# Performance work log

Hardware: AMD Instinct MI355X
Metric: run time of the kernel (lower is better)

The kernel has to match this reference:

```python
"""Two layers of a hybrid chunk-causal streaming encoder, one inference step for two request groups.

Layer i uses token mixer (i mod 2): mixer A (even layers) is chunked multi-head attention over a
9-chunk key band with a learned clipped relative-position bias. Mixer B (odd layers) is a chunked
gMLP spatial-gating unit on 128-position blocks with a chunk-causal (64-granular) lower-triangular
position-mixing matrix per channel group. Every layer is followed by a gated ConvFFN (causal
depthwise conv of width 3 between up-projection and activation). Pre-RMSNorm, plain residuals,
final RMSNorm. CHUNK = 64.

Inputs:
  x_prompt        (BATCH, SEQ, D_MODEL)                            first frames of new streams, positions 0..SEQ-1
  x_sample        (DEC_BATCH, DEC_SEQ, D_MODEL)                    new frames, positions PAST_LEN..PAST_LEN+DEC_SEQ-1
  cache_a_k/v     (N_A, DEC_BATCH, min(512, PAST_LEN), N_HEADS, HEAD_DIM)  newest K/V rows readable by the band
  state_ffn_conv  (DEPTH, DEC_BATCH, 2, 2*D_FF)                    last 2 up-projected ConvFFN rows per layer
  followed by the weights.
Outputs (tuple):
  y_prompt        (BATCH, SEQ, D_MODEL)
  y_sample        (DEC_BATCH, DEC_SEQ, D_MODEL)
  new_k_prompt    (N_A, BATCH, min(512, SEQ), N_HEADS, HEAD_DIM)   band cache left by the prompt
  new_v_prompt    (N_A, BATCH, min(512, SEQ), N_HEADS, HEAD_DIM)
  new_k_sample    (N_A, DEC_BATCH, DEC_SEQ, N_HEADS, HEAD_DIM)     new K rows of the sample frames
  new_v_sample    (N_A, DEC_BATCH, DEC_SEQ, N_HEADS, HEAD_DIM)
  new_gmlp_v      (N_B, DEC_BATCH, DEC_SEQ, GMLP_WIDTH)            normalised v rows of the open 128-block
  new_conv_prompt (DEPTH, BATCH, 2, 2*D_FF)                        last 2 up-projected rows
  new_conv_sample (DEPTH, DEC_BATCH, 2, 2*D_FF)                    updated conv buffer
"""
import jax, jax.numpy as jnp
from jax import lax

D_MODEL = 1024
BATCH = 2
SEQ = 8192
DEPTH = 2
DEC_BATCH = 8
DEC_SEQ = 32
PAST_LEN = 2048

CHUNK = 64
N_MIXERS = 2
N_HEADS = 16
HEAD_DIM = D_MODEL // N_HEADS
PAST_CHUNKS = 8
REACH = PAST_CHUNKS * CHUNK
BAND = (PAST_CHUNKS + 1) * CHUNK
MAX_REL = 128
N_REL = 2 * MAX_REL + 1
MLP_BLOCK = 128
GMLP_WIDTH = D_MODEL
N_GROUPS = 16
GROUP_DIM = GMLP_WIDTH // N_GROUPS
D_FF = 2816
CONV_W = 3
N_A = (DEPTH + 1) // 2
N_B = DEPTH // 2
EPS = 1e-6
NEG = -1e30


def rms_norm(x, g):
    xf = x.astype(jnp.float32)
    y = xf * lax.rsqrt(jnp.mean(xf * xf, axis=-1, keepdims=True) + EPS)
    return (y * g.astype(jnp.float32)).astype(x.dtype)


def rel_bias(table, rel):
    idx = jnp.clip(rel, -MAX_REL, MAX_REL) + MAX_REL
    return table[:, idx].astype(jnp.float32)


def qkv_heads(h, w_qkv):
    B, T, _ = h.shape
    q, k, v = jnp.split(h @ w_qkv, 3, axis=-1)
    shp = (B, T, N_HEADS, HEAD_DIM)
    return q.reshape(shp), k.reshape(shp), v.reshape(shp)


def band_attn_prompt(h, w_qkv, table, w_o):
    B, S, _ = h.shape
    nc = S // CHUNK
    q, k, v = qkv_heads(h, w_qkv)
    pad = ((0, 0), (REACH, 0), (0, 0), (0, 0))
    kpad, vpad = jnp.pad(k, pad), jnp.pad(v, pad)
    rel = jnp.arange(CHUNK)[:, None] - jnp.arange(BAND)[None, :] + REACH
    bias = rel_bias(table, rel)
    scale = HEAD_DIM ** -0.5

    def one_chunk(c):
        start = c * CHUNK
        q_c = lax.dynamic_slice_in_dim(q, start, CHUNK, axis=1)
        k_c = lax.dynamic_slice_in_dim(kpad, start, BAND, axis=1)
        v_c = lax.dynamic_slice_in_dim(vpad, start, BAND, axis=1)
        s = jnp.einsum('bqhd,bkhd->bhqk', q_c, k_c).astype(jnp.float32) * scale + bias
        valid = (start - REACH + jnp.arange(BAND)) >= 0
        s = jnp.where(valid, s, NEG)
        p = jax.nn.softmax(s, axis=-1).astype(v.dtype)
        return jnp.einsum('bhqk,bkhd->bqhd', p, v_c)

    o = lax.map(one_chunk, jnp.arange(nc))
    o = jnp.moveaxis(o, 0, 1).reshape(B, S, D_MODEL)
    keep = min(REACH, S)
    return o @ w_o, k[:, S - keep:], v[:, S - keep:]


def band_attn_sample(h, cache_k, cache_v, w_qkv, table, w_o):
    B, T, _ = h.shape
    ca = cache_k.shape[1]
    q, k, v = qkv_heads(h, w_qkv)
    k_all = jnp.concatenate([cache_k.astype(k.dtype), k], axis=1)
    v_all = jnp.concatenate([cache_v.astype(v.dtype), v], axis=1)
    qpos = PAST_LEN + jnp.arange(T)
    kpos = jnp.concatenate([PAST_LEN - ca + jnp.arange(ca), PAST_LEN + jnp.arange(T)])
    bias = rel_bias(table, qpos[:, None] - kpos[None, :])
    s = jnp.einsum('bqhd,bkhd->bhqk', q, k_all).astype(jnp.float32) * (HEAD_DIM ** -0.5) + bias
    p = jax.nn.softmax(s, axis=-1).astype(v.dtype)
    o = jnp.einsum('bhqk,bkhd->bqhd', p, v_all).reshape(B, T, D_MODEL)
    return o @ w_o, k, v


def chunk_causal_mask(n):
    pos = jnp.arange(n)
    return (pos[None, :] // CHUNK) <= (pos[:, None] // CHUNK)


def gmlp_proj(h, w_in, v_gain):
    z = jax.nn.gelu(h @ w_in, approximate=False)
    u, v = jnp.split(z, 2, axis=-1)
    return u, rms_norm(v, v_gain)


def gmlp_prompt(h, w_in, v_gain, w_s, b_s, w_out):
    B, S, _ = h.shape
    nb = S // MLP_BLOCK
    u, v = gmlp_proj(h, w_in, v_gain)
    ws = jnp.where(chunk_causal_mask(MLP_BLOCK), w_s, 0.0)
    vb = v.reshape(B, nb, MLP_BLOCK, N_GROUPS, GROUP_DIM)
    mixed = jnp.einsum('gpq,bnqgd->bnpgd', ws.astype(v.dtype), vb) + b_s.T[None, None, :, :, None].astype(v.dtype)
    return (u * mixed.reshape(B, S, GMLP_WIDTH)) @ w_out


def gmlp_sample(h, w_in, v_gain, w_s, b_s, w_out):
    B, T, _ = h.shape
    u, v = gmlp_proj(h, w_in, v_gain)
    ws = jnp.where(chunk_causal_mask(MLP_BLOCK), w_s, 0.0)[:, :T, :T]
    vb = v.reshape(B, T, N_GROUPS, GROUP_DIM)
    mixed = jnp.einsum('gpq,bqgd->bpgd', ws.astype(v.dtype), vb) + b_s[:, :T].T[None, :, :, None].astype(v.dtype)
    return (u * mixed.reshape(B, T, GMLP_WIDTH)) @ w_out, v


def conv_ffn(h, hist, w_up, conv_w, conv_b, w_down):
    a = h @ w_up
    T = a.shape[1]
    full = jnp.concatenate([hist.astype(a.dtype), a], axis=1)
    c = conv_b.astype(a.dtype)
    for j in range(CONV_W):
        c = c + full[:, j:j + T] * conv_w[j].astype(a.dtype)
    gate, val = jnp.split(c, 2, axis=-1)
    return (jax.nn.silu(gate) * val) @ w_down, full[:, -(CONV_W - 1):]


def setup_inputs(seed: int = 0) -> dict:
    key = jax.random.key(seed)
    ks = jax.random.split(key, 24)
    nrm = lambda k, shp, s: jax.random.normal(k, shp, jnp.float32) * s
    ca = min(REACH, PAST_LEN)
    return {
        "x_prompt": nrm(ks[0], (BATCH, SEQ, D_MODEL), 1.0),
        "x_sample": nrm(ks[1], (DEC_BATCH, DEC_SEQ, D_MODEL), 1.0),
        "cache_a_k": nrm(ks[2], (N_A, DEC_BATCH, ca, N_HEADS, HEAD_DIM), 1.0),
        "cache_a_v": nrm(ks[3], (N_A, DEC_BATCH, ca, N_HEADS, HEAD_DIM), 1.0),
        "state_ffn_conv": nrm(ks[4], (DEPTH, DEC_BATCH, CONV_W - 1, 2 * D_FF), 1.0),
        "ln_mix": 1.0 + nrm(ks[5], (DEPTH, D_MODEL), 0.05),
        "ln_ffn": 1.0 + nrm(ks[6], (DEPTH, D_MODEL), 0.05),
        "ln_final": 1.0 + nrm(ks[7], (D_MODEL,), 0.05),
        "a_w_qkv": nrm(ks[8], (N_A, D_MODEL, 3 * D_MODEL), D_MODEL ** -0.5),
        "a_rel_bias": nrm(ks[9], (N_A, N_HEADS, N_REL), 0.5),
        "a_w_o": nrm(ks[10], (N_A, D_MODEL, D_MODEL), D_MODEL ** -0.5),
        "b_w_in": nrm(ks[11], (N_B, D_MODEL, 2 * GMLP_WIDTH), D_MODEL ** -0.5),
        "b_v_norm": 1.0 + nrm(ks[12], (N_B, GMLP_WIDTH), 0.05),
        "b_w_s": nrm(ks[13], (N_B, N_GROUPS, MLP_BLOCK, MLP_BLOCK), MLP_BLOCK ** -0.5),
        "b_bias_s": 1.0 + nrm(ks[14], (N_B, N_GROUPS, MLP_BLOCK), 0.1),
        "b_w_out": nrm(ks[15], (N_B, GMLP_WIDTH, D_MODEL), GMLP_WIDTH ** -0.5),
        "f_w_up": nrm(ks[16], (DEPTH, D_MODEL, 2 * D_FF), D_MODEL ** -0.5),
        "f_conv_w": nrm(ks[17], (DEPTH, CONV_W, 2 * D_FF), CONV_W ** -0.5),
        "f_conv_b": nrm(ks[18], (DEPTH, 2 * D_FF), 0.02),
        "f_w_down": nrm(ks[19], (DEPTH, D_FF, D_MODEL), D_FF ** -0.5),
    }


def reference(x_prompt, x_sample, cache_a_k, cache_a_v, state_ffn_conv,
              ln_mix, ln_ffn, ln_final,
              a_w_qkv, a_rel_bias, a_w_o,
              b_w_in, b_v_norm, b_w_s, b_bias_s, b_w_out,
              f_w_up, f_conv_w, f_conv_b, f_w_down):
    xp, xs = x_prompt, x_sample
    kp_l, vp_l, ks_l, vs_l, gv_l, cp_l, cs_l = [], [], [], [], [], [], []
    for i in range(DEPTH):
        j = i // N_MIXERS
        hp = rms_norm(xp, ln_mix[i])
        hs = rms_norm(xs, ln_mix[i])
        if i % N_MIXERS == 0:
            op, kp, vp = band_attn_prompt(hp, a_w_qkv[j], a_rel_bias[j], a_w_o[j])
            os_, kn, vn = band_attn_sample(hs, cache_a_k[j], cache_a_v[j], a_w_qkv[j], a_rel_bias[j], a_w_o[j])
            kp_l.append(kp); vp_l.append(vp); ks_l.append(kn); vs_l.append(vn)
        else:
            op = gmlp_prompt(hp, b_w_in[j], b_v_norm[j], b_w_s[j], b_bias_s[j], b_w_out[j])
            os_, gv = gmlp_sample(hs, b_w_in[j], b_v_norm[j], b_w_s[j], b_bias_s[j], b_w_out[j])
            gv_l.append(gv)
        xp = xp + op
        xs = xs + os_
        hp = rms_norm(xp, ln_ffn[i])
        hs = rms_norm(xs, ln_ffn[i])
        zero_hist = jnp.zeros((xp.shape[0], CONV_W - 1, 2 * D_FF), xp.dtype)
        fp, cp = conv_ffn(hp, zero_hist, f_w_up[i], f_conv_w[i], f_conv_b[i], f_w_down[i])
        fs, cs = conv_ffn(hs, state_ffn_conv[i], f_w_up[i], f_conv_w[i], f_conv_b[i], f_w_down[i])
        cp_l.append(cp); cs_l.append(cs)
        xp = xp + fp
        xs = xs + fs
    y_prompt = rms_norm(xp, ln_final)
    y_sample = rms_norm(xs, ln_final)
    return (y_prompt, y_sample, jnp.stack(kp_l), jnp.stack(vp_l), jnp.stack(ks_l), jnp.stack(vs_l),
            jnp.stack(gv_l), jnp.stack(cp_l), jnp.stack(cs_l))
```

## Files before the change

kernel.hip:

```cpp
#include <hip/hip_runtime.h>
#include <cstdio>
#include <cstdint>

#define LAS __attribute__((address_space(3)))
typedef unsigned short bf16_t;
typedef short bf16x8 __attribute__((ext_vector_type(8)));
typedef short s16x4 __attribute__((ext_vector_type(4)));
typedef float f32x2 __attribute__((ext_vector_type(2)));
typedef float f32x4 __attribute__((ext_vector_type(4)));
typedef float f32x16 __attribute__((ext_vector_type(16)));
typedef unsigned u32x2 __attribute__((ext_vector_type(2)));
typedef unsigned u32x4 __attribute__((ext_vector_type(4)));

constexpr int D = 1024, SEQ = 8192, NB = 2, MP = NB * SEQ, DB = 8, DT = 32, MS = DB * DT, MT = MP + MS;
constexpr int NH = 16, HD = 64, FF = 2816, FF2 = 5632, CA = 512, NREL = 257;
constexpr float EPS = 1e-6f, LOG2E = 1.4426950408889634f, C2 = 0.125f * LOG2E;
constexpr int NWAVES = 8, NTHR = 512;

constexpr size_t MiB = 1u << 20;
constexpr size_t WS_CTL = 0;
constexpr size_t WS_WQKV = 1 * MiB, WS_WO = 7 * MiB, WS_WIN = 9 * MiB, WS_WOUT = 13 * MiB, WS_WUP = 15 * MiB, WS_WDN = 37 * MiB;
constexpr size_t WUP_L = (size_t)FF2 * D * 2, WDN_L = (size_t)D * FF * 2;
constexpr size_t WS_XB = 48 * MiB + 65536;
constexpr size_t WS_Q = 82 * MiB, WS_K = 116 * MiB, WS_V = 150 * MiB;
constexpr size_t WS_G = 82 * MiB;
constexpr size_t WS_CK = 184 * MiB, WS_CV = 192 * MiB;
constexpr size_t WS_SSQ = 200 * MiB;
constexpr size_t WS_SSQV = 201 * MiB;
constexpr size_t WS_SSQS = 202 * MiB;
constexpr size_t WS_SSQVS = 202 * MiB + 65536;
constexpr size_t WS_OB = 204 * MiB;
constexpr size_t WS_END = 238 * MiB;

constexpr size_t O_YP = 0, O_YS = O_YP + (size_t)MP * D, O_KP = O_YS + (size_t)MS * D, O_VP = O_KP + (size_t)NB * CA * D, O_KS = O_VP + (size_t)NB * CA * D,
                 O_VS = O_KS + (size_t)MS * D, O_GV = O_VS + (size_t)MS * D, O_CP = O_GV + (size_t)MS * D, O_CS = O_CP + (size_t)2 * NB * 2 * FF2, O_END = O_CS + (size_t)2 * DB * 2 * FF2;

constexpr int RING_BYTES = 131072;
constexpr int L_XBUF = 131072, L_RSTAB = 139264, L_PTAB = 140288;
constexpr int L_MISC = 144384;
constexpr int LDS_BYTES = 155648;

__device__ __forceinline__ unsigned cvt_pk_bf16(float lo, float hi) { unsigned r; asm volatile("v_cvt_pk_bf16_f32 %0, %1, %2" : "=v"(r) : "v"(lo), "v"(hi)); return r; }
__device__ __forceinline__ float bf2f(unsigned h) { return __uint_as_float(h << 16); }
__device__ __forceinline__ int crow(int r, int hi) { return (r & 3) + 8 * (r >> 2) + 4 * hi; }
#define LDS_WAIT() asm volatile("s_waitcnt lgkmcnt(0)" ::: "memory")
#define VM_WAIT() asm volatile("s_waitcnt vmcnt(0)" ::: "memory")
#define RAW_BAR() do { asm volatile("s_waitcnt lgkmcnt(0)" ::: "memory"); __builtin_amdgcn_s_barrier(); asm volatile("" ::: "memory"); } while (0)
__device__ __forceinline__ float wave_sum(float v) {
#pragma unroll
    for (int o = 1; o < 64; o <<= 1) v += __shfl_xor(v, o);
    return v;
}
__device__ __forceinline__ f32x2 gelu_pk(f32x2 v) {
    const f32x2 av = __builtin_elementwise_abs(v), d = av * 0.2316418882f + 1.0f;
    f32x2 t; t.x = __builtin_amdgcn_rcpf(d.x); t.y = __builtin_amdgcn_rcpf(d.y);
    f32x2 q = t * 0.5307027145f + (-0.7265760135f); q = q * t + 0.7107068705f; q = q * t + (-0.142248368f); q = q * t + 0.127414796f; q = q * t;
    const f32x2 s = (v * v) * (-0.72134752044f);
    f32x2 e; e.x = __builtin_amdgcn_exp2f(s.x); e.y = __builtin_amdgcn_exp2f(s.y);
    const f32x2 m = v * (q * e), r = v - m;
    f32x2 o; o.x = v.x < 0.f ? m.x : r.x; o.y = v.y < 0.f ? m.y : r.y; return o;
}
__device__ __forceinline__ float gelu1(float x) { f32x2 r = gelu_pk((f32x2){x, x}); return r.x; }
__device__ __forceinline__ float silu1(float x) { return x * __builtin_amdgcn_rcpf(1.0f + __builtin_amdgcn_exp2f(-x * LOG2E)); }

namespace pg8 {
constexpr int BM = 256, BK = 64, HALF = 128, HTB = HALF * BK * 2, NXCD = 8, WGM = 8;
__host__ __device__ __forceinline__ int lds_byte(int r, int c) { const int st = (r >> 4) * 2 + (c >> 5), rr = r & 15, cc = c & 31, ob = rr * 64 + cc * 2; return st * 1024 + (ob ^ (((ob >> 9) & 1) << 5)); }
__host__ __device__ __forceinline__ void stage_rc(int b, int& R, int& C) { const int st = b / 1024, sb = b % 1024, swz = sb ^ (((sb >> 9) & 1) << 5); R = (st >> 1) * 16 + swz / 64; C = (st & 1) * 32 + (swz % 64) / 2; }
__host__ __device__ __forceinline__ int perm32(int rho) { const int n = rho >> 4, i = rho & 15; return 8 * (i >> 2) + 4 * n + (i & 3); }

struct Unit { int pm, pn, arow; };
struct Gemm { const bf16_t* A; const bf16_t* Bt; int K; };

struct StaticOrder {
    int nM, nN, nwg, G, c, up;
    __device__ void init(int nM_, int nN_, int G_, int c_, int up_) { nM = nM_; nN = nN_; nwg = nM * nN; G = G_; c = c_; up = up_; }
    __device__ bool next(int i, Unit& u) const {
        const long L = (long)i * G + c; if (L >= nwg) return false;
        int wgid = (int)L; { const int q = nwg / NXCD, r = nwg % NXCD, xcd = wgid % NXCD, off = wgid / NXCD; wgid = (xcd < r ? xcd * (q + 1) : r * (q + 1) + (xcd - r) * q) + off; }
        const int nig = WGM * nN, gid = wgid / nig, fm = gid * WGM, gsz = (nM - fm) < WGM ? (nM - fm) : WGM;
        u.pm = fm + ((wgid % nig) % gsz); u.pn = (wgid % nig) / gsz;
        u.arow = up ? ((u.pm / 33) * SEQ + 254 * (u.pm % 33) - 2) : u.pm * BM;
        return true;
    }
};

template <class Epi, class Sched>
__device__ __forceinline__ void gemm_phase(LAS unsigned char* lds, const Gemm g, const Sched& S, const Epi& E, const int tid) {
    const int wid = __builtin_amdgcn_readfirstlane(tid >> 6), lane = tid & 63, wr = wid >> 2, wc = wid & 3, fr = lane & 15, fq = lane >> 4;
    const int K = g.K, nt = K / BK;
    unsigned voffA[2], voffB[2];
#pragma unroll
    for (int i = 0; i < 2; ++i) { int R, C; stage_rc(tid * 16 + i * 8192, R, C); const int Rb = Epi::PERM ? ((R & ~31) + perm32(R & 31)) : R;
        voffA[i] = (unsigned)(R * K + C) * 2u; voffB[i] = (unsigned)(Rb * K + C) * 2u; }
    const size_t kstep = (size_t)(BK * 2);
    const size_t hstep = (size_t)HALF * K * 2;
    const size_t tstep = 2 * hstep;
    const size_t rstep = (size_t)K * 2;
    const unsigned ldsw = (unsigned)wid * 1024u;
    const int aoff = lds_byte(wr * 64 + fr, fq * 8), boff = lds_byte(wc * 32 + fr, fq * 8);
#define PG8_SA(b, h) (((b) * 2 + (h)) * HTB)
#define PG8_SB(b, h) ((4 + (b) * 2 + (h)) * HTB)
#define PG8_STAGE(bufoff, gbase, voff) do { _Pragma("unroll") for (int _i = 0; _i < 2; ++_i) \
        __builtin_amdgcn_global_load_lds((const unsigned*)((const char*)(gbase) + (voff)[_i]), (LAS unsigned*)(lds + (bufoff) + ldsw + _i * 8192), 16, 0, 0); } while (0)
#define PG8_LDA(dst, b, h) do { _Pragma("unroll") for (int m = 0; m < 4; ++m) _Pragma("unroll") for (int k = 0; k < 2; ++k) dst[m][k] = *(const LAS bf16x8*)(lds + PG8_SA(b, h) + aoff + m * 2048 + k * 1024); } while (0)
#define PG8_LDB(dst, b, h) do { _Pragma("unroll") for (int n = 0; n < 2; ++n) _Pragma("unroll") for (int k = 0; k < 2; ++k) dst[n][k] = *(const LAS bf16x8*)(lds + PG8_SB(b, h) + boff + n * 2048 + k * 1024); } while (0)
#define PG8_MMA(ai, bj, At, Bt) do { __builtin_amdgcn_s_setprio(1); _Pragma("unroll") for (int m = 0; m < 4; ++m) _Pragma("unroll") for (int n = 0; n < 2; ++n) _Pragma("unroll") for (int k = 0; k < 2; ++k) \
        acc[ai][bj][m][n] = __builtin_amdgcn_mfma_f32_16x16x32_bf16(Bt[n][k], At[m][k], acc[ai][bj][m][n], 0, 0, 0); __builtin_amdgcn_s_setprio(0); } while (0)
#define PG8_WAIT_V(n) asm volatile("s_waitcnt vmcnt(" #n ")" ::: "memory")
#define PG8_WAIT_L(n) asm volatile("s_waitcnt lgkmcnt(" #n ")" ::: "memory")
#define PG8_BAR __builtin_amdgcn_s_barrier()
#define PG8_SCHED __builtin_amdgcn_sched_barrier(0)
    Unit cur, nxt; int ui = 0;
    if (!S.next(0, cur)) return;
    f32x4 acc[2][2][4][2];
#pragma unroll
    for (int a = 0; a < 2; ++a)
#pragma unroll
        for (int b = 0; b < 2; ++b)
#pragma unroll
            for (int m = 0; m < 4; ++m)
#pragma unroll
                for (int n = 0; n < 2; ++n) acc[a][b][m][n] = (f32x4){0.f, 0.f, 0.f, 0.f};
    bf16x8 At[4][2], B0[2][2], B1[2][2];
    const char* cA = (const char*)g.A + (ptrdiff_t)cur.arow * (ptrdiff_t)rstep; const char* cB = (const char*)g.Bt + (size_t)cur.pn * tstep;
    PG8_STAGE(PG8_SB(0, 0), cB, voffB); PG8_STAGE(PG8_SB(0, 1), cB + hstep, voffB); PG8_STAGE(PG8_SA(0, 0), cA, voffA); PG8_STAGE(PG8_SA(0, 1), cA + hstep, voffA);
    if (wr == 1) PG8_BAR;
    PG8_WAIT_V(2); PG8_BAR;
    PG8_STAGE(PG8_SB(1, 0), cB + kstep, voffB); PG8_STAGE(PG8_SA(1, 0), cA + kstep, voffA); PG8_STAGE(PG8_SB(1, 1), cB + hstep + kstep, voffB);
    PG8_WAIT_V(6); PG8_BAR;
    for (;;) {
        const bool has_next = S.next(ui + 1, nxt);
        const char* nA = has_next ? (const char*)g.A + (ptrdiff_t)nxt.arow * (ptrdiff_t)rstep : cA; const char* nB = has_next ? (const char*)g.Bt + (size_t)nxt.pn * tstep : cB;
        for (int t = 0; t < nt; t += 2) {
            const bool last = (t == nt - 2);
            const char* a1 = cA + (size_t)(t + 1) * kstep;
            const char* a2 = last ? nA : cA + (size_t)(t + 2) * kstep; const char* b2 = last ? nB : cB + (size_t)(t + 2) * kstep;
            const char* a3 = a2 + kstep; const char* b3 = b2 + kstep;
            PG8_LDB(B0, 0, 0); PG8_LDB(B1, 0, 1); PG8_SCHED; PG8_LDA(At, 0, 0); PG8_STAGE(PG8_SA(1, 1), a1 + hstep, voffA);
            PG8_WAIT_V(8); PG8_WAIT_L(0); PG8_BAR; PG8_MMA(0, 0, At, B0); PG8_MMA(0, 1, At, B1); PG8_BAR; PG8_SCHED;
            PG8_LDA(At, 0, 1); PG8_STAGE(PG8_SB(0, 0), b2, voffB); PG8_STAGE(PG8_SB(0, 1), b2 + hstep, voffB); PG8_STAGE(PG8_SA(0, 0), a2, voffA);
            PG8_WAIT_V(8); PG8_WAIT_L(0); PG8_BAR; PG8_MMA(1, 0, At, B0); PG8_MMA(1, 1, At, B1); PG8_BAR; PG8_SCHED;
            PG8_LDB(B0, 1, 0); PG8_LDB(B1, 1, 1); PG8_SCHED; PG8_LDA(At, 1, 0); PG8_STAGE(PG8_SA(0, 1), a2 + hstep, voffA);
            PG8_WAIT_V(8); PG8_WAIT_L(0); PG8_BAR; PG8_MMA(0, 0, At, B0); PG8_MMA(0, 1, At, B1); PG8_BAR; PG8_SCHED;
            PG8_LDA(At, 1, 1); PG8_STAGE(PG8_SB(1, 0), b3, voffB); PG8_STAGE(PG8_SB(1, 1), b3 + hstep, voffB); PG8_STAGE(PG8_SA(1, 0), a3, voffA);
            PG8_WAIT_V(8); PG8_WAIT_L(0); PG8_BAR; PG8_MMA(1, 0, At, B0); PG8_MMA(1, 1, At, B1); PG8_BAR; PG8_SCHED;
        }
        if (wr == 0) PG8_BAR;
        E(acc, cur, wr, wc, fr, fq, lds, tid);
        if (!has_next) break;
#pragma unroll
        for (int a = 0; a < 2; ++a)
#pragma unroll
            for (int b = 0; b < 2; ++b)
#pragma unroll
                for (int m = 0; m < 4; ++m)
#pragma unroll
                    for (int n = 0; n < 2; ++n) acc[a][b][m][n] = (f32x4){0.f, 0.f, 0.f, 0.f};
        cur = nxt; cA = nA; cB = nB; ++ui;
        if (wr == 1) PG8_BAR;
    }
    PG8_WAIT_V(0);
    PG8_BAR;
#undef PG8_SA
#undef PG8_SB
#undef PG8_STAGE
#undef PG8_LDA
#undef PG8_LDB
#undef PG8_MMA
#undef PG8_WAIT_V
#undef PG8_WAIT_L
#undef PG8_BAR
#undef PG8_SCHED
}
}

typedef f32x4 AccT[2][2][4][2];

__device__ __forceinline__ void rs_table(LAS unsigned char* lds, const float* ssq, int tok0, int tid) {
    LAS float* rst = (LAS float*)(lds + L_RSTAB);
    if (tid < 256) { int tok = tok0 + tid; tok = tok < 0 ? 0 : (tok >= MT ? MT - 1 : tok);
        const float s = (ssq[tok] + ssq[MT + tok]) + (ssq[2 * MT + tok] + ssq[3 * MT + tok]); rst[tid] = 1.0f / sqrtf(s * (1.0f / D) + EPS); }
    RAW_BAR();
}

struct EpiQKV {
    static constexpr bool PERM = true;
    bf16_t* O; size_t split_stride; const float* ssq; float* okp; float* ovp;
    __device__ __forceinline__ void operator()(const AccT& acc, const pg8::Unit& u, int wr, int wc, int fr, int fq, LAS unsigned char* lds, int tid) const {
        rs_table(lds, ssq, u.pm * 256, tid);
        const LAS float* rst = (const LAS float*)(lds + L_RSTAB);
        const int t = u.pn >> 2, colt = (u.pn & 3) * 256; bf16_t* base = O + (size_t)t * split_stride; const float sc = (t == 0) ? C2 : 1.0f;
        const bool side = (t >= 1) && ((u.pm & 31) >= 30);
        float* sp = (t == 1 ? okp : ovp) + ((size_t)((u.pm >> 5) * CA + (u.pm & 1) * 256)) * D;
        const int col0 = colt + wc * 32 + 8 * fq;
#pragma unroll
        for (int ai = 0; ai < 2; ++ai)
#pragma unroll
            for (int m = 0; m < 4; ++m) { const int r = ai * 128 + wr * 64 + m * 16 + fr; const float rs = rst[r] * sc; bf16_t* rowp = base + (size_t)(u.pm * 256 + r) * D + col0;
#pragma unroll
                for (int bj = 0; bj < 2; ++bj) { const f32x4 v0 = acc[ai][bj][m][0] * rs, v1 = acc[ai][bj][m][1] * rs;
                    u32x4 w; w.x = cvt_pk_bf16(v0[0], v0[1]); w.y = cvt_pk_bf16(v0[2], v0[3]); w.z = cvt_pk_bf16(v1[0], v1[1]); w.w = cvt_pk_bf16(v1[2], v1[3]);
                    *(u32x4*)(rowp + bj * 128) = w;
                    if (side) { float* s = sp + (size_t)r * D + col0 + bj * 128; *(f32x4*)s = v0; *(f32x4*)(s + 4) = v1; } } }
    }
};

struct EpiRes {
    static constexpr bool PERM = false;
    bf16_t* xb; float* ssq;
    __device__ __forceinline__ void operator()(const AccT& acc, const pg8::Unit& u, int wr, int wc, int fr, int fq, LAS unsigned char* lds, int tid) const {
        LAS float* P = (LAS float*)(lds + L_PTAB);
        const int col0 = u.pn * 256 + wc * 32 + 4 * fq;
#pragma unroll
        for (int ai = 0; ai < 2; ++ai)
#pragma unroll
            for (int m = 0; m < 4; ++m) { const int r = ai * 128 + wr * 64 + m * 16 + fr; const size_t off = (size_t)(u.pm * 256 + r) * D + col0; float s = 0.f;
                u32x2 bb[2][2];
#pragma unroll
                for (int bj = 0; bj < 2; ++bj)
#pragma unroll
                    for (int n = 0; n < 2; ++n) bb[bj][n] = *(const u32x2*)(xb + off + bj * 128 + n * 16);
#pragma unroll
                for (int bj = 0; bj < 2; ++bj)
#pragma unroll
                    for (int n = 0; n < 2; ++n) { const f32x4 a4 = acc[ai][bj][m][n]; const u32x2 b2 = bb[bj][n];
                        const float v0 = bf2f(b2.x & 0xffffu) + a4[0], v1 = bf2f(b2.x >> 16) + a4[1], v2 = bf2f(b2.y & 0xffffu) + a4[2], v3 = bf2f(b2.y >> 16) + a4[3];
                        s += (v0 * v0 + v1 * v1) + (v2 * v2 + v3 * v3);
                        u32x2 w; w.x = cvt_pk_bf16(v0, v1); w.y = cvt_pk_bf16(v2, v3); *(u32x2*)(xb + off + bj * 128 + n * 16) = w; }
                s += __shfl_xor(s, 16); s += __shfl_xor(s, 32);
                if (fq == 0) P[r * 4 + wc] = s; }
        RAW_BAR();
        if (tid < 256) { const f32x4 p = *(const LAS f32x4*)(P + tid * 4); ssq[(size_t)u.pn * MT + u.pm * 256 + tid] = (p[0] + p[1]) + (p[2] + p[3]); }
    }
};

struct EpiIn {
    static constexpr bool PERM = true;
    bf16_t* O; size_t split_stride; const float* ssq; float* ssqv;
    __device__ __forceinline__ void operator()(const AccT& acc, const pg8::Unit& u, int wr, int wc, int fr, int fq, LAS unsigned char* lds, int tid) const {
        rs_table(lds, ssq, u.pm * 256, tid);
        const LAS float* rst = (const LAS float*)(lds + L_RSTAB); LAS float* P = (LAS float*)(lds + L_PTAB);
        const int t = u.pn >> 2, colt = (u.pn & 3) * 256; bf16_t* base = O + (size_t)t * split_stride;
        const int col0 = colt + wc * 32 + 8 * fq;
#pragma unroll
        for (int ai = 0; ai < 2; ++ai)
#pragma unroll
            for (int m = 0; m < 4; ++m) { const int r = ai * 128 + wr * 64 + m * 16 + fr; const float rs = rst[r]; bf16_t* rowp = base + (size_t)(u.pm * 256 + r) * D + col0; float s = 0.f;
#pragma unroll
                for (int bj = 0; bj < 2; ++bj) { const f32x4 x0 = acc[ai][bj][m][0] * rs, x1 = acc[ai][bj][m][1] * rs;
                    const f32x2 a = gelu_pk((f32x2){x0[0], x0[1]}), b = gelu_pk((f32x2){x0[2], x0[3]}), c = gelu_pk((f32x2){x1[0], x1[1]}), d = gelu_pk((f32x2){x1[2], x1[3]});
                    s += (a.x * a.x + a.y * a.y) + (b.x * b.x + b.y * b.y) + (c.x * c.x + c.y * c.y) + (d.x * d.x + d.y * d.y);
                    u32x4 w; w.x = cvt_pk_bf16(a.x, a.y); w.y = cvt_pk_bf16(b.x, b.y); w.z = cvt_pk_bf16(c.x, c.y); w.w = cvt_pk_bf16(d.x, d.y);
                    *(u32x4*)(rowp + bj * 128) = w; }
                if (t == 1) { s += __shfl_xor(s, 16); s += __shfl_xor(s, 32); if (fq == 0) P[r * 4 + wc] = s; } }
        if (t == 1) { RAW_BAR();
            if (tid < 256) { const f32x4 p = *(const LAS f32x4*)(P + tid * 4); ssqv[(size_t)(u.pn & 3) * MT + u.pm * 256 + tid] = (p[0] + p[1]) + (p[2] + p[3]); } }
    }
};

__device__ __forceinline__ float dpp_shr1(float v) { return __builtin_bit_cast(float, __builtin_amdgcn_update_dpp(0, __builtin_bit_cast(int, v), 0x111, 0xf, 0xf, true)); }
__device__ __forceinline__ float dpp_shr2(float v) { return __builtin_bit_cast(float, __builtin_amdgcn_update_dpp(0, __builtin_bit_cast(int, v), 0x112, 0xf, 0xf, true)); }
__device__ __forceinline__ float dpp_shl15(float v) { return __builtin_bit_cast(float, __builtin_amdgcn_update_dpp(0, __builtin_bit_cast(int, v), 0x10f, 0xf, 0xf, true)); }
__device__ __forceinline__ float dpp_shl14(float v) { return __builtin_bit_cast(float, __builtin_amdgcn_update_dpp(0, __builtin_bit_cast(int, v), 0x10e, 0xf, 0xf, true)); }

struct EpiUp {
    static constexpr bool PERM = true;
    bf16_t* G; const float* ssq; const float* cw; const float* cb; float* ocp;
    __device__ __forceinline__ void operator()(AccT& acc, const pg8::Unit& u, int wr, int wc, int fr, int fq, LAS unsigned char* lds, int tid) const {
        const int b = u.pm / 33, j = u.pm % 33, tok0 = u.arow;
        rs_table(lds, ssq, tok0, tid);
        const LAS float* rst = (const LAS float*)(lds + L_RSTAB); LAS float* xbuf = (LAS float*)(lds + L_XBUF);
#pragma unroll
        for (int ai = 0; ai < 2; ++ai)
#pragma unroll
            for (int m = 0; m < 4; ++m) { const float rs = rst[ai * 128 + wr * 64 + m * 16 + fr];
#pragma unroll
                for (int bj = 0; bj < 2; ++bj)
#pragma unroll
                    for (int n = 0; n < 2; ++n) acc[ai][bj][m][n] *= rs; }
        if (j == 0 && wr == 0 && fr < 2) {
#pragma unroll
            for (int bj = 0; bj < 2; ++bj)
#pragma unroll
                for (int n = 0; n < 2; ++n) acc[0][bj][0][n] = (f32x4){0.f, 0.f, 0.f, 0.f}; }
        const int cl = wc * 32 + 8 * fq;
        if (j == 32 && wr == 1 && fr < 2) {
#pragma unroll
            for (int bj = 0; bj < 2; ++bj)
#pragma unroll
                for (int n = 0; n < 2; ++n) *(f32x4*)(ocp + (size_t)(b * 2 + fr) * FF2 + bj * FF + u.pn * 128 + cl + 4 * n) = acc[0][bj][0][n]; }
        if (fr >= 14) {
#pragma unroll
            for (int ai = 0; ai < 2; ++ai)
#pragma unroll
                for (int bj = 0; bj < 2; ++bj)
#pragma unroll
                    for (int n = 0; n < 2; ++n) *(LAS f32x4*)(xbuf + ((2 * ai + wr) * 2 + (fr - 14)) * 256 + bj * 128 + cl + 4 * n) = acc[ai][bj][3][n]; }
        RAW_BAR();
        const int bend = (b + 1) * SEQ;
#pragma unroll
        for (int n = 0; n < 2; ++n) {
            f32x4 w0[2], w1[2], w2[2], cbv[2];
#pragma unroll
            for (int bj = 0; bj < 2; ++bj) { const int oc = bj * FF + u.pn * 128 + cl + 4 * n;
                w0[bj] = *(const f32x4*)(cw + oc); w1[bj] = *(const f32x4*)(cw + FF2 + oc); w2[bj] = *(const f32x4*)(cw + 2 * FF2 + oc); cbv[bj] = *(const f32x4*)(cb + oc); }
#pragma unroll
            for (int ai = 0; ai < 2; ++ai) {
                const int ps = (2 * ai + wr + 3) & 3;
#pragma unroll
                for (int m = 3; m >= 0; --m) {
                    f32x4 c[2];
#pragma unroll
                    for (int bj = 0; bj < 2; ++bj) {
                        const f32x4 cur = acc[ai][bj][m][n];
                        f32x4 prv; if (m > 0) prv = acc[ai][bj][m - 1][n]; else prv = *(const LAS f32x4*)(xbuf + (ps * 2 + (fr & 1)) * 256 + bj * 128 + cl + 4 * n);
                        f32x4 o;
#pragma unroll
                        for (int e = 0; e < 4; ++e) { float v = cbv[bj][e] + w2[bj][e] * cur[e];
                            v += w1[bj][e] * (dpp_shr1(cur[e]) + dpp_shl15(prv[e]));
                            v += w0[bj][e] * (dpp_shr2(cur[e]) + dpp_shl14(prv[e])); o[e] = v; }
                        c[bj] = o; }
                    const int tr = ai * 128 + wr * 64 + m * 16 + fr, tok = tok0 + tr;
                    if (tr >= 2 && tok < bend) {
                        u32x2 w;
                        w.x = cvt_pk_bf16(silu1(c[0][0]) * c[1][0], silu1(c[0][1]) * c[1][1]); w.y = cvt_pk_bf16(silu1(c[0][2]) * c[1][2], silu1(c[0][3]) * c[1][3]);
                        *(u32x2*)(G + (size_t)tok * FF + u.pn * 128 + cl + 4 * n) = w; }
                }
            }
        }
    }
};

constexpr int L_SPART = 0, L_SC = 32768, L_SRS = 40960;
template <int K, class BRow>
__device__ __forceinline__ void stask_mm(LAS unsigned char* lds, const bf16_t* A, int arow0, const bf16_t* Bt, BRow brow, const int tid) {
    const int lane = tid & 63, r32 = lane & 31, hi = lane >> 5, w = tid >> 6;
    constexpr int KW = K / 8, NK = KW / 16;
    const bf16_t* ap = A + (size_t)(arow0 + r32) * K + w * KW + hi * 8;
    const bf16_t* bp = Bt + (size_t)brow(r32) * K + w * KW + hi * 8;
    f32x16 acc;
#pragma unroll
    for (int r = 0; r < 16; ++r) acc[r] = 0.f;
#pragma unroll 11
    for (int ks = 0; ks < NK; ++ks) { const bf16x8 a = *(const bf16x8*)(ap + ks * 16), b = *(const bf16x8*)(bp + ks * 16); acc = __builtin_amdgcn_mfma_f32_32x32x16_bf16(a, b, acc, 0, 0, 0); }
    LAS float* part = (LAS float*)(lds + L_SPART) + w * 1024;
#pragma unroll
    for (int r = 0; r < 16; ++r) part[crow(r, hi) * 32 + r32] = acc[r];
    __syncthreads();
    LAS float* C = (LAS float*)(lds + L_SC); const LAS float* P0 = (const LAS float*)(lds + L_SPART);
#pragma unroll
    for (int i = 0; i < 2; ++i) { const int e = tid + i * 512; float s = 0.f;
#pragma unroll
        for (int ww = 0; ww < 8; ++ww) s += P0[ww * 1024 + e];
        C[(e >> 5) * 33 + (e & 31)] = s; }
    __syncthreads();
}
__device__ __forceinline__ void srs_table(LAS unsigned char* lds, const float* ssqs, int mt, int tid) {
    const int row = tid >> 4, jj = tid & 15; float s = ssqs[(size_t)jj * MS + mt * 32 + row] + ssqs[(size_t)(jj + 16) * MS + mt * 32 + row];
    s += __shfl_xor(s, 1); s += __shfl_xor(s, 2); s += __shfl_xor(s, 4); s += __shfl_xor(s, 8);
    if (jj == 0) ((LAS float*)(lds + L_SRS))[row] = 1.0f / sqrtf(s * (1.0f / D) + EPS);
}

namespace att {
constexpr int NS = 6, SLOTB = 8192;
constexpr int L_K = 0, L_V = NS * SLOTB, L_OST = 2 * NS * SLOTB, L_BIAS = 131072, L_WSF = 132352;
#define SBAR() __builtin_amdgcn_sched_barrier(0)
__device__ __forceinline__ void glds16(const void* gsrc, unsigned lds_dst) { unsigned keep;
    asm volatile("s_mov_b32 %0, m0\n\ts_mov_b32 m0, %2\n\ts_nop 0\n\tglobal_load_lds_dwordx4 %1, off\n\ts_mov_b32 m0, %0" : "=&s"(keep) : "v"(gsrc), "s"(lds_dst) : "memory"); }
#define WAIT_BAR(N) asm volatile("s_waitcnt vmcnt(" #N ") lgkmcnt(0)\n\ts_barrier" ::: "memory")

struct State { float m, l; f32x16 o[2]; };

__device__ __forceinline__ void tile(State& st, const bf16x8 (&qr)[4], unsigned kslot, unsigned vslot, float cinit, bool near, int base, bool mask1, const LAS float* tab, LAS float* wsf, int r32, int hi, int lane) {
    f32x16 p0, p1;
    { const LAS char* kb = (const LAS char*)(uintptr_t)kslot + hi * 1024 + r32 * 16;
        f32x16 ci;
// ... 323 lines not shown
#pragma unroll
            for (int jj = 0; jj < 4; ++jj) { const f32x4 v = ((const f32x4*)src)[lane + 64 * jj]; u32x2 w; w.x = cvt_pk_bf16(v[0], v[1]); w.y = cvt_pk_bf16(v[2], v[3]); ((u32x2*)dst)[lane + 64 * jj] = w; } }
    }
    GRID_BAR();

    PH(1) { PHASE_VARS
        for (int task = vcu; task < DB * 96; task += G) { const int mt = task / 96, nt = task % 96;
            srs_table(lds, SSQS, mt, tid);
            stask_mm<D>(lds, XB, MP + 32 * mt, Wqkv_t, [&](int jn) { return 32 * nt + jn; }, tid);
            const LAS float* C = (const LAS float*)(lds + L_SC); const LAS float* rs = (const LAS float*)(lds + L_SRS);
            const int row = tid >> 4, c0 = (tid & 15) * 2, n = 32 * nt + c0, t = n >> 10, nn = n & 1023; const float r_ = rs[row];
            const float v0 = C[row * 33 + c0] * r_, v1 = C[row * 33 + c0 + 1] * r_; const float sc = t == 0 ? C2 : 1.0f;
            bf16_t* dst = (t == 0 ? QB : (t == 1 ? KB : VB)) + (size_t)(MP + 32 * mt + row) * D + nn; *(unsigned*)dst = cvt_pk_bf16(v0 * sc, v1 * sc);
            if (t >= 1) { float* o = out + (t == 1 ? O_KS : O_VS) + (size_t)(32 * mt + row) * D + nn; *(f32x2*)o = (f32x2){v0, v1}; }
            __syncthreads();
        }
        pg8::Gemm g{XB, Wqkv_t, D}; pg8::StaticOrder S; S.init(MP / 256, 3 * D / 256, G, bx, 0);
        EpiQKV E{QB, (size_t)(WS_K - WS_Q) / 2, SSQ, out + O_KP, out + O_VP};
        pg8::gemm_phase<EpiQKV, pg8::StaticOrder>(lds, g, S, E, tid);
    }
    GRID_BAR();

    PH(2) { PHASE_VARS
        LAS float* tab = (LAS float*)(lds + att::L_BIAS);
        const int per = (NB * NH * 32 + G - 1) / G;
        int lasth = -1;
        for (int id = vcu * per; id < (vcu + 1) * per && id < NB * NH * 32; ++id) { const int bh = id >> 5, qg = id & 31, b = bh / NH, h = bh % NH;
            if (h != lasth) { __syncthreads(); for (int i = tid; i < NREL; i += NTHR) tab[i] = rel_bias[h * NREL + i] * LOG2E; __syncthreads(); lasth = h; }
            att::prompt_unit(b, h, qg, QB, KB, VB, OB, lds, tid); }
        for (int id = vcu; id < DB * NH; id += G) { const int b = id / NH, h = id % NH;
            if (h != lasth) { __syncthreads(); for (int i = tid; i < NREL; i += NTHR) tab[i] = rel_bias[h * NREL + i] * LOG2E; __syncthreads(); lasth = h; }
            att::sample_unit(b, h, QB, KB, VB, CKB, CVB, OB, lds, tid); }
    }
    GRID_BAR();

#define RES_PHASE(A_, Wt_, KK) do { \
        for (int task = vcu; task < DB * 32; task += G) { const int mt = task / 32, nt = task % 32; \
            stask_mm<KK>(lds, A_, MP + 32 * mt, Wt_, [&](int jn) { return 32 * nt + jn; }, tid); \
            const LAS float* C = (const LAS float*)(lds + L_SC); \
            const int row = tid >> 4, c0 = (tid & 15) * 2, n = 32 * nt + c0; unsigned* xp_ = (unsigned*)(XB + (size_t)(MP + 32 * mt + row) * D + n); \
            const unsigned bb = *xp_; const float v0 = bf2f(bb & 0xffffu) + C[row * 33 + c0], v1 = bf2f(bb >> 16) + C[row * 33 + c0 + 1]; \
            *xp_ = cvt_pk_bf16(v0, v1); \
            float s_ = v0 * v0 + v1 * v1; s_ += __shfl_xor(s_, 1); s_ += __shfl_xor(s_, 2); s_ += __shfl_xor(s_, 4); s_ += __shfl_xor(s_, 8); \
            if ((tid & 15) == 0) SSQS[(size_t)nt * MS + 32 * mt + row] = s_; \
            __syncthreads(); } \
        pg8::Gemm g{A_, Wt_, KK}; pg8::StaticOrder S; S.init(MP / 256, D / 256, G, bx, 0); \
        EpiRes E{XB, SSQ}; \
        pg8::gemm_phase<EpiRes, pg8::StaticOrder>(lds, g, S, E, tid); } while (0)
    PH(3) { PHASE_VARS RES_PHASE(OB, Wo_t, D); }
    GRID_BAR();

#define UP_PHASE(L_) do { \
        const bf16_t* Wup_ = (const bf16_t*)(ws + WS_WUP + (L_) * WUP_L); const float* cw_ = conv_w + (size_t)(L_) * 3 * FF2; const float* cb_ = conv_b + (size_t)(L_) * FF2; \
        for (int task = vcu; task < DB * 176; task += G) { const int mt = task / 176, nt = task % 176; \
            srs_table(lds, SSQS, mt, tid); \
            stask_mm<D>(lds, XB, MP + 32 * mt, Wup_, [&](int jn) { const int gc = 16 * nt + (jn & 15); return 256 * (gc >> 7) + (gc & 127) + 128 * (jn >> 4); }, tid); \
            LAS float* C = (LAS float*)(lds + L_SC); const LAS float* rs = (const LAS float*)(lds + L_SRS); \
            { const int row = tid >> 4, c0 = (tid & 15) * 2; const float r_ = rs[row]; C[row * 33 + c0] *= r_; C[row * 33 + c0 + 1] *= r_; } \
            __syncthreads(); \
            { const int row = tid >> 4, jn = tid & 15, gc = 16 * nt + jn; const float* hs = state_conv + ((size_t)((L_) * DB + mt) * 2) * FF2; float cc[2]; \
                _Pragma("unroll") for (int v = 0; v < 2; ++v) { const int oc = v * FF + gc, tc = jn + 16 * v; \
                    const float a0 = C[row * 33 + tc], a1 = row >= 1 ? C[(row - 1) * 33 + tc] : hs[FF2 + oc], a2 = row >= 2 ? C[(row - 2) * 33 + tc] : hs[(size_t)row * FF2 + oc]; \
                    cc[v] = cb_[oc] + cw_[oc] * a2 + cw_[FF2 + oc] * a1 + cw_[2 * FF2 + oc] * a0; \
                    if (row >= 30) out[O_CS + ((size_t)((L_) * DB + mt) * 2 + (row - 30)) * FF2 + oc] = a0; } \
                GB[(size_t)(MP + 32 * mt + row) * FF + gc] = (bf16_t)(cvt_pk_bf16(silu1(cc[0]) * cc[1], 0.f) & 0xffffu); } \
            __syncthreads(); } \
        pg8::Gemm g{XB, Wup_, D}; pg8::StaticOrder S; S.init(66, FF2 / 256, G, bx, 1); \
        EpiUp E{GB, SSQ, cw_, cb_, out + O_CP + (size_t)(L_) * NB * 2 * FF2}; \
        pg8::gemm_phase<EpiUp, pg8::StaticOrder>(lds, g, S, E, tid); } while (0)
    PH(4) { PHASE_VARS UP_PHASE(0); }
    GRID_BAR();
    PH(5) { PHASE_VARS RES_PHASE(GB, (const bf16_t*)(ws + WS_WDN), FF); }
    GRID_BAR();

    PH(6) { PHASE_VARS
        for (int task = vcu; task < DB * 64; task += G) { const int mt = task / 64, nt = task % 64;
            srs_table(lds, SSQS, mt, tid);
            stask_mm<D>(lds, XB, MP + 32 * mt, Win_t, [&](int jn) { return 32 * nt + jn; }, tid);
            const LAS float* C = (const LAS float*)(lds + L_SC); const LAS float* rs = (const LAS float*)(lds + L_SRS);
            const int row = tid >> 4, c0 = (tid & 15) * 2, n = 32 * nt + c0, t = n >> 10, nn = n & 1023; const float r_ = rs[row];
            const f32x2 z = gelu_pk((f32x2){C[row * 33 + c0] * r_, C[row * 33 + c0 + 1] * r_});
            *(unsigned*)((t == 0 ? QB : KB) + (size_t)(MP + 32 * mt + row) * D + nn) = cvt_pk_bf16(z.x, z.y);
            if (t == 1) { float s_ = z.x * z.x + z.y * z.y; s_ += __shfl_xor(s_, 1); s_ += __shfl_xor(s_, 2); s_ += __shfl_xor(s_, 4); s_ += __shfl_xor(s_, 8);
                if ((tid & 15) == 0) SSQVS[(size_t)(nt - 32) * MS + 32 * mt + row] = s_; }
            __syncthreads();
        }
        pg8::Gemm g{XB, Win_t, D}; pg8::StaticOrder S; S.init(MP / 256, 2 * D / 256, G, bx, 0);
        EpiIn E{QB, (size_t)(WS_K - WS_Q) / 2, SSQ, SSQV};
        pg8::gemm_phase<EpiIn, pg8::StaticOrder>(lds, g, S, E, tid);
    }
    GRID_BAR();

    PH(7) { PHASE_VARS
        const int per = (128 * 8 + G - 1) / G;
        for (int id = vcu * per; id < (vcu + 1) * per && id < 128 * 8; ++id) gate::unit(false, id >> 3, id & 7, QB, KB, SSQV, SSQVS, v_norm, w_s, bias_s, out + O_GV, lds, tid);
        for (int id = vcu; id < DB * 8; id += G) gate::unit(true, id >> 3, id & 7, QB, KB, SSQV, SSQVS, v_norm, w_s, bias_s, out + O_GV, lds, tid);
    }
    GRID_BAR();

    PH(8) { PHASE_VARS RES_PHASE(QB, Wout_t, D); }
    GRID_BAR();
    PH(9) { PHASE_VARS UP_PHASE(1); }
    GRID_BAR();
    PH(10) { PHASE_VARS RES_PHASE(GB, (const bf16_t*)(ws + WS_WDN + WDN_L), FF); }
    GRID_BAR();

    PH(11) { PHASE_VARS
        const int gw = vcu * NWAVES + wave, NGW = G * NWAVES;
        f32x4 gn[4];
#pragma unroll
        for (int jj = 0; jj < 4; ++jj) gn[jj] = ((const f32x4*)ln_final)[lane + 64 * jj];
        for (int m = gw; m < MT; m += NGW) {
            float s;
            if (m < MP) s = (SSQ[m] + SSQ[MT + m]) + (SSQ[2 * MT + m] + SSQ[3 * MT + m]);
            else { s = lane < 32 ? SSQS[(size_t)lane * MS + (m - MP)] : 0.f; s = wave_sum(s); }
            const float rs = 1.0f / sqrtf(s * (1.0f / D) + EPS);
            const u32x2* xr = (const u32x2*)(XB + (size_t)m * D); f32x4* yr = (f32x4*)(out + (size_t)m * D);
#pragma unroll
            for (int jj = 0; jj < 4; ++jj) { const u32x2 b2 = xr[lane + 64 * jj]; f32x4 v = (f32x4){bf2f(b2.x & 0xffffu), bf2f(b2.x >> 16), bf2f(b2.y & 0xffffu), bf2f(b2.y >> 16)}; yr[lane + 64 * jj] = v * rs * gn[jj]; }
        }
    }
// ... 23 lines not shown
```

Before: 1.274 ms.

## Fold sample-token up-projection and conv into the prompt up-projection GEMM

After: 1.219 ms. 1.04x faster.

```diff
diff --git a/kernel.hip b/kernel.hip
--- a/kernel.hip
+++ b/kernel.hip
@@ -36,8 +36,8 @@
                  O_VS = O_KS + (size_t)MS * D, O_GV = O_VS + (size_t)MS * D, O_CP = O_GV + (size_t)MS * D, O_CS = O_CP + (size_t)2 * NB * 2 * FF2, O_END = O_CS + (size_t)2 * DB * 2 * FF2;
 
 constexpr int RING_BYTES = 131072;
-constexpr int L_XBUF = 131072, L_RSTAB = 139264, L_PTAB = 140288;
-constexpr int L_MISC = 144384;
+constexpr int L_XBUF = 131072, L_RSTAB = 147456, L_PTAB = 148480;
+constexpr int L_MISC = 152576;
 constexpr int LDS_BYTES = 155648;
 
 __device__ __forceinline__ unsigned cvt_pk_bf16(float lo, float hi) { unsigned r; asm volatile("v_cvt_pk_bf16_f32 %0, %1, %2" : "=v"(r) : "v"(lo), "v"(hi)); return r; }
@@ -80,7 +80,7 @@
         int wgid = (int)L; { const int q = nwg / NXCD, r = nwg % NXCD, xcd = wgid % NXCD, off = wgid / NXCD; wgid = (xcd < r ? xcd * (q + 1) : r * (q + 1) + (xcd - r) * q) + off; }
         const int nig = WGM * nN, gid = wgid / nig, fm = gid * WGM, gsz = (nM - fm) < WGM ? (nM - fm) : WGM;
         u.pm = fm + ((wgid % nig) % gsz); u.pn = (wgid % nig) / gsz;
-        u.arow = up ? ((u.pm / 33) * SEQ + 254 * (u.pm % 33) - 2) : u.pm * BM;
+        u.arow = up ? (u.pm == 66 ? MP : (u.pm / 33) * SEQ + 254 * (u.pm % 33) - 2) : u.pm * BM;
         return true;
     }
 };
@@ -187,7 +187,8 @@
 struct EpiQKV {
     static constexpr bool PERM = true;
     bf16_t* O; size_t split_stride; const float* ssq; float* okp; float* ovp;
-    __device__ __forceinline__ void operator()(const AccT& acc, const pg8::Unit& u, int wr, int wc, int fr, int fq, LAS unsigned char* lds, int tid) const {
+    __device__ __forceinline__ void operator()(const AccT& acc, const pg8::Unit& u, int wr, int wc, int fr0, int fq0, LAS unsigned char* lds, int tid0) const {
+        int fr = fr0, fq = fq0, tid = tid0; asm volatile("" : "+v"(fr), "+v"(fq), "+v"(tid));
         rs_table(lds, ssq, u.pm * 256, tid);
         const LAS float* rst = (const LAS float*)(lds + L_RSTAB);
         const int t = u.pn >> 2, colt = (u.pn & 3) * 256; bf16_t* base = O + (size_t)t * split_stride; const float sc = (t == 0) ? C2 : 1.0f;
@@ -209,7 +210,8 @@
 struct EpiRes {
     static constexpr bool PERM = false;
     bf16_t* xb; float* ssq;
-    __device__ __forceinline__ void operator()(const AccT& acc, const pg8::Unit& u, int wr, int wc, int fr, int fq, LAS unsigned char* lds, int tid) const {
+    __device__ __forceinline__ void operator()(const AccT& acc, const pg8::Unit& u, int wr, int wc, int fr0, int fq0, LAS unsigned char* lds, int tid0) const {
+        int fr = fr0, fq = fq0, tid = tid0; asm volatile("" : "+v"(fr), "+v"(fq), "+v"(tid));
         LAS float* P = (LAS float*)(lds + L_PTAB);
         const int col0 = u.pn * 256 + wc * 32 + 4 * fq;
 #pragma unroll
@@ -238,7 +240,8 @@
 struct EpiIn {
     static constexpr bool PERM = true;
     bf16_t* O; size_t split_stride; const float* ssq; float* ssqv;
-    __device__ __forceinline__ void operator()(const AccT& acc, const pg8::Unit& u, int wr, int wc, int fr, int fq, LAS unsigned char* lds, int tid) const {
+    __device__ __forceinline__ void operator()(const AccT& acc, const pg8::Unit& u, int wr, int wc, int fr0, int fq0, LAS unsigned char* lds, int tid0) const {
+        int fr = fr0, fq = fq0, tid = tid0; asm volatile("" : "+v"(fr), "+v"(fq), "+v"(tid));
         rs_table(lds, ssq, u.pm * 256, tid);
         const LAS float* rst = (const LAS float*)(lds + L_RSTAB); LAS float* P = (LAS float*)(lds + L_PTAB);
         const int t = u.pn >> 2, colt = (u.pn & 3) * 256; bf16_t* base = O + (size_t)t * split_stride;
@@ -266,10 +269,18 @@
 
 struct EpiUp {
     static constexpr bool PERM = true;
-    bf16_t* G; const float* ssq; const float* cw; const float* cb; float* ocp;
-    __device__ __forceinline__ void operator()(AccT& acc, const pg8::Unit& u, int wr, int wc, int fr, int fq, LAS unsigned char* lds, int tid) const {
-        const int b = u.pm / 33, j = u.pm % 33, tok0 = u.arow;
-        rs_table(lds, ssq, tok0, tid);
+    bf16_t* G; const float* ssq; const float* ssqs; const float* cw; const float* cb; float* ocp; const float* hist; float* ocs;
+    __device__ __forceinline__ void operator()(AccT& acc, const pg8::Unit& u, int wr, int wc, int fr0, int fq0, LAS unsigned char* lds, int tid0) const {
+        int fr = fr0, fq = fq0, tid = tid0; asm volatile("" : "+v"(fr), "+v"(fq), "+v"(tid));
+        const bool smp = u.pm == 66;
+        const int b = u.pm / 33, j = smp ? 1 : u.pm % 33, tok0 = u.arow;
+        if (!smp) rs_table(lds, ssq, tok0, tid);
+        else { LAS float* rst_ = (LAS float*)(lds + L_RSTAB);
+            if (tid < 256) { float s = 0.f;
+#pragma unroll 8
+                for (int jj = 0; jj < 32; ++jj) s += ssqs[(size_t)jj * MS + tid];
+                rst_[tid] = 1.0f / sqrtf(s * (1.0f / D) + EPS); }
+            RAW_BAR(); }
         const LAS float* rst = (const LAS float*)(lds + L_RSTAB); LAS float* xbuf = (LAS float*)(lds + L_XBUF);
 #pragma unroll
         for (int ai = 0; ai < 2; ++ai)
@@ -290,15 +301,36 @@
             for (int bj = 0; bj < 2; ++bj)
 #pragma unroll
                 for (int n = 0; n < 2; ++n) *(f32x4*)(ocp + (size_t)(b * 2 + fr) * FF2 + bj * FF + u.pn * 128 + cl + 4 * n) = acc[0][bj][0][n]; }
+        if (smp && fr >= 14) {
+            const int cl_ = cl;
+#pragma unroll
+            for (int ai = 0; ai < 2; ++ai)
+#pragma unroll
+                for (int mh = 0; mh < 2; ++mh)
+#pragma unroll
+                    for (int bj = 0; bj < 2; ++bj)
+#pragma unroll
+                        for (int n = 0; n < 2; ++n) *(f32x4*)(ocs + (size_t)((4 * ai + 2 * wr + mh) * 2 + (fr - 14)) * FF2 + bj * FF + u.pn * 128 + cl_ + 4 * n) = acc[ai][bj][2 * mh + 1][n]; }
         if (fr >= 14) {
-#pragma unroll
-            for (int ai = 0; ai < 2; ++ai)
-#pragma unroll
-                for (int bj = 0; bj < 2; ++bj)
-#pragma unroll
-                    for (int n = 0; n < 2; ++n) *(LAS f32x4*)(xbuf + ((2 * ai + wr) * 2 + (fr - 14)) * 256 + bj * 128 + cl + 4 * n) = acc[ai][bj][3][n]; }
+            if (!smp) {
+#pragma unroll
+                for (int ai = 0; ai < 2; ++ai)
+#pragma unroll
+                    for (int bj = 0; bj < 2; ++bj)
+#pragma unroll
+                        for (int n = 0; n < 2; ++n) {
+                            *(LAS f32x4*)(xbuf + (((2 * ai + wr) * 2 + 1) * 2 + (fr - 14)) * 256 + bj * 128 + cl + 4 * n) = acc[ai][bj][1][n];
+                            if (2 * ai + wr < 3) *(LAS f32x4*)(xbuf + (((2 * ai + wr + 1) * 2) * 2 + (fr - 14)) * 256 + bj * 128 + cl + 4 * n) = acc[ai][bj][3][n]; }
+            } else {
+#pragma unroll 1
+                for (int q4 = 0; q4 < 4; ++q4) { const int q = (q4 >> 1) * 4 + wr * 2 + (q4 & 1);
+#pragma unroll 1
+                    for (int bj = 0; bj < 2; ++bj) { const f32x4 h0 = *(const f32x4*)(hist + (size_t)(q * 2 + (fr - 14)) * FF2 + bj * FF + u.pn * 128 + cl), h1 = *(const f32x4*)(hist + (size_t)(q * 2 + (fr - 14)) * FF2 + bj * FF + u.pn * 128 + cl + 4);
+                        *(LAS f32x4*)(xbuf + (q * 2 + (fr - 14)) * 256 + bj * 128 + cl) = h0; *(LAS f32x4*)(xbuf + (q * 2 + (fr - 14)) * 256 + bj * 128 + cl + 4) = h1; } }
+            }
+        }
         RAW_BAR();
-        const int bend = (b + 1) * SEQ;
+        const int bend = smp ? MT : (b + 1) * SEQ;
 #pragma unroll
         for (int n = 0; n < 2; ++n) {
             f32x4 w0[2], w1[2], w2[2], cbv[2];
@@ -307,14 +339,15 @@
                 w0[bj] = *(const f32x4*)(cw + oc); w1[bj] = *(const f32x4*)(cw + FF2 + oc); w2[bj] = *(const f32x4*)(cw + 2 * FF2 + oc); cbv[bj] = *(const f32x4*)(cb + oc); }
 #pragma unroll
             for (int ai = 0; ai < 2; ++ai) {
-                const int ps = (2 * ai + wr + 3) & 3;
 #pragma unroll
                 for (int m = 3; m >= 0; --m) {
                     f32x4 c[2];
 #pragma unroll
                     for (int bj = 0; bj < 2; ++bj) {
                         const f32x4 cur = acc[ai][bj][m][n];
-                        f32x4 prv; if (m > 0) prv = acc[ai][bj][m - 1][n]; else prv = *(const LAS f32x4*)(xbuf + (ps * 2 + (fr & 1)) * 256 + bj * 128 + cl + 4 * n);
+                        f32x4 prv;
+                        if (m & 1) prv = acc[ai][bj][m - 1][n];
+                        else prv = *(const LAS f32x4*)(xbuf + (((2 * ai + wr) * 2 + (m >> 1)) * 2 + (fr & 1)) * 256 + bj * 128 + cl + 4 * n);
                         f32x4 o;
 #pragma unroll
                         for (int e = 0; e < 4; ++e) { float v = cbv[bj][e] + w2[bj][e] * cur[e];
@@ -322,7 +355,7 @@
                             v += w0[bj][e] * (dpp_shr2(cur[e]) + dpp_shl14(prv[e])); o[e] = v; }
                         c[bj] = o; }
                     const int tr = ai * 128 + wr * 64 + m * 16 + fr, tok = tok0 + tr;
-                    if (tr >= 2 && tok < bend) {
+                    if ((smp || tr >= 2) && tok < bend) {
                         u32x2 w;
                         w.x = cvt_pk_bf16(silu1(c[0][0]) * c[1][0], silu1(c[0][1]) * c[1][1]); w.y = cvt_pk_bf16(silu1(c[0][2]) * c[1][2], silu1(c[0][3]) * c[1][3]);
                         *(u32x2*)(G + (size_t)tok * FF + u.pn * 128 + cl + 4 * n) = w; }
@@ -752,21 +785,8 @@
 
 #define UP_PHASE(L_) do { \
         const bf16_t* Wup_ = (const bf16_t*)(ws + WS_WUP + (L_) * WUP_L); const float* cw_ = conv_w + (size_t)(L_) * 3 * FF2; const float* cb_ = conv_b + (size_t)(L_) * FF2; \
-        for (int task = vcu; task < DB * 176; task += G) { const int mt = task / 176, nt = task % 176; \
-            srs_table(lds, SSQS, mt, tid); \
-            stask_mm<D>(lds, XB, MP + 32 * mt, Wup_, [&](int jn) { const int gc = 16 * nt + (jn & 15); return 256 * (gc >> 7) + (gc & 127) + 128 * (jn >> 4); }, tid); \
-            LAS float* C = (LAS float*)(lds + L_SC); const LAS float* rs = (const LAS float*)(lds + L_SRS); \
-            { const int row = tid >> 4, c0 = (tid & 15) * 2; const float r_ = rs[row]; C[row * 33 + c0] *= r_; C[row * 33 + c0 + 1] *= r_; } \
-            __syncthreads(); \
-            { const int row = tid >> 4, jn = tid & 15, gc = 16 * nt + jn; const float* hs = state_conv + ((size_t)((L_) * DB + mt) * 2) * FF2; float cc[2]; \
-                _Pragma("unroll") for (int v = 0; v < 2; ++v) { const int oc = v * FF + gc, tc = jn + 16 * v; \
-                    const float a0 = C[row * 33 + tc], a1 = row >= 1 ? C[(row - 1) * 33 + tc] : hs[FF2 + oc], a2 = row >= 2 ? C[(row - 2) * 33 + tc] : hs[(size_t)row * FF2 + oc]; \
-                    cc[v] = cb_[oc] + cw_[oc] * a2 + cw_[FF2 + oc] * a1 + cw_[2 * FF2 + oc] * a0; \
-                    if (row >= 30) out[O_CS + ((size_t)((L_) * DB + mt) * 2 + (row - 30)) * FF2 + oc] = a0; } \
-                GB[(size_t)(MP + 32 * mt + row) * FF + gc] = (bf16_t)(cvt_pk_bf16(silu1(cc[0]) * cc[1], 0.f) & 0xffffu); } \
-            __syncthreads(); } \
-        pg8::Gemm g{XB, Wup_, D}; pg8::StaticOrder S; S.init(66, FF2 / 256, G, bx, 1); \
-        EpiUp E{GB, SSQ, cw_, cb_, out + O_CP + (size_t)(L_) * NB * 2 * FF2}; \
+        pg8::Gemm g{XB, Wup_, D}; pg8::StaticOrder S; S.init(67, FF2 / 256, G, bx, 1); \
+        EpiUp E{GB, SSQ, SSQS, cw_, cb_, out + O_CP + (size_t)(L_) * NB * 2 * FF2, state_conv + (size_t)(L_) * DB * 2 * FF2, out + O_CS + (size_t)(L_) * DB * 2 * FF2}; \
         pg8::gemm_phase<EpiUp, pg8::StaticOrder>(lds, g, S, E, tid); } while (0)
     PH(4) { PHASE_VARS UP_PHASE(0); }
     GRID_BAR();
```
